# Kernel tuning notes

Measured on AMD Instinct MI355X. Metric: run time of the kernel, lower is better.

## Reference

```python
import jax, jax.numpy as jnp
from jax import lax

D_MODEL = 2048
BATCH = 4
SEQ = 2048
DEPTH = 4
DEC_BATCH = 16
DEC_SEQ = 64
PAST_LEN = 4096


CONV_DIM = D_MODEL // 4
CONV_WIDTH = 31
POOL_DIM = D_MODEL // 4
POOL_WINDOWS = (2, 4, 8, 16)
POOL_GROUPS = len(POOL_WINDOWS)
POOL_GROUP_DIM = POOL_DIM // POOL_GROUPS
POOL_MAX = max(POOL_WINDOWS)
RWKV_DIM = D_MODEL // 2
HEAD_SIZE = 64
RWKV_HEADS = RWKV_DIM // HEAD_SIZE
DECAY_LORA = 64
AAA_LORA = 64
GATE_LORA = 64
RWKV_PROJ = 3 * RWKV_DIM + DECAY_LORA + AAA_LORA + GATE_LORA
MIX_DIM = CONV_DIM + POOL_DIM + RWKV_DIM
IN_PROJ = 2 * CONV_DIM + POOL_DIM + RWKV_PROJ
D_FF = -(-(8 * D_MODEL) // (3 * 256)) * 256

RMS_EPS = 1e-6
LN_EPS = 1e-5
GN_EPS = 64e-5


def rms_norm(x, g):
    xf = x.astype(jnp.float32)
    y = xf * lax.rsqrt(jnp.mean(xf * xf, axis=-1, keepdims=True) + RMS_EPS)
    return (y * g.astype(jnp.float32)).astype(x.dtype)


def conv_mixer(z, hist, conv_w, conv_b, ln_g, ln_b):
    val, gate = jnp.split(z, 2, axis=-1)
    u = val * jax.nn.sigmoid(gate)
    u_pad = jnp.concatenate([hist.astype(u.dtype), u], axis=1)
    h = lax.conv_general_dilated(u_pad, conv_w[:, None, :].astype(u.dtype), window_strides=(1,),
                                 padding='VALID', dimension_numbers=('NWC', 'WIO', 'NWC'),
                                 feature_group_count=CONV_DIM) + conv_b
    hf = h.astype(jnp.float32)
    mu = jnp.mean(hf, axis=-1, keepdims=True)
    var = jnp.mean(jnp.square(hf - mu), axis=-1, keepdims=True)
    hn = (hf - mu) * lax.rsqrt(var + LN_EPS) * ln_g.astype(jnp.float32) + ln_b.astype(jnp.float32)
    out = jax.nn.silu(hn).astype(z.dtype)
    return out, u_pad[:, -(CONV_WIDTH - 1):]


def pool_mixer(p, hist, start_pos, pool_w, pool_scale):
    B, L, _ = p.shape
    p_pad = jnp.concatenate([hist.astype(p.dtype), p], axis=1)
    pf = p_pad.astype(jnp.float32)
    csum = jnp.concatenate([jnp.zeros_like(pf[:, :1]), jnp.cumsum(pf, axis=1)], axis=1)
    end = csum[:, POOL_MAX:]
    pos = start_pos + jnp.arange(L)
    means = []
    for gi, w in enumerate(POOL_WINDOWS):
        sl = slice(gi * POOL_GROUP_DIM, (gi + 1) * POOL_GROUP_DIM)
        begin = csum[:, POOL_MAX - w:POOL_MAX - w + L, sl]
        cnt = jnp.minimum(w, pos + 1).astype(jnp.float32)[None, :, None]
        means.append((end[..., sl] - begin) / cnt)
    d = (jnp.concatenate(means, axis=-1) - pf[:, POOL_MAX - 1:]).astype(p.dtype)
    d = jnp.einsum('blgc,gcd->blgd', d.reshape(B, L, POOL_GROUPS, POOL_GROUP_DIM), pool_w)
    out = d.reshape(B, L, POOL_DIM) * pool_scale
    return out, p_pad[:, -(POOL_MAX - 1):]


def rwkv_mixer(q, shift_prev, wkv_state, mu, w0, w_up, a0, a_up, g_up, k_k, k_a, r_k, gn_g, gn_b):
    B, L, _ = q.shape
    H, N = RWKV_HEADS, HEAD_SIZE
    f32 = jnp.float32
    q_prev = jnp.concatenate([shift_prev.astype(q.dtype), q[:, :-1]], axis=1)
    qs = q + (q_prev - q) * mu
    c0 = 3 * RWKV_DIM
    r, k, v, w_lo, a_lo, g_lo = jnp.split(
        qs, [RWKV_DIM, 2 * RWKV_DIM, c0, c0 + DECAY_LORA, c0 + DECAY_LORA + AAA_LORA], axis=-1)
    w = -jax.nn.softplus(-(w0 + jnp.tanh(w_lo) @ w_up).astype(f32)) - 0.5
    decay = jnp.exp(-jnp.exp(w))
    a = jax.nn.sigmoid((a0 + a_lo @ a_up).astype(f32))
    g = jax.nn.sigmoid(g_lo) @ g_up
    hd = lambda t: t.astype(f32).reshape(B, L, H, N)
    r, k, v, decay, a = hd(r), hd(k), hd(v), hd(decay), hd(a)
    kk = k * k_k.astype(f32).reshape(H, N)
    kk = kk * lax.rsqrt(jnp.maximum(jnp.sum(kk * kk, axis=-1, keepdims=True), 1e-24))
    k = k * (1.0 + (a - 1.0) * k_a.astype(f32).reshape(H, N))

    def step(S, inp):
        r_t, w_t, k_t, v_t, kk_t, a_t = inp
        sa = jnp.einsum('bhij,bhj->bhi', S, -kk_t)
        S = (S * w_t[:, :, None, :] + sa[..., None] * (kk_t * a_t)[:, :, None, :]
             + v_t[..., None] * k_t[:, :, None, :])
        return S, jnp.einsum('bhij,bhj->bhi', S, r_t)

    xs = tuple(jnp.moveaxis(t, 1, 0) for t in (r, decay, k, v, kk, a))
    S_final, y = lax.scan(step, wkv_state.astype(f32), xs)
    y = jnp.moveaxis(y, 0, 1)
    ym = jnp.mean(y, axis=-1, keepdims=True)
    yv = jnp.mean(jnp.square(y - ym), axis=-1, keepdims=True)
    yn = (y - ym) * lax.rsqrt(yv + GN_EPS) * gn_g.astype(f32).reshape(H, N) + gn_b.astype(f32).reshape(H, N)
    bonus = jnp.sum(r * k * r_k.astype(f32), axis=-1, keepdims=True) * v
    out = (yn + bonus).reshape(B, L, RWKV_DIM).astype(q.dtype) * g
    return out, q[:, -1:], S_final


def trunk(x, cache_conv, cache_pool, state_shift, state_wkv, start_pos,
          norm_mix, w_in, conv_w, conv_b, conv_ln_g, conv_ln_b, pool_w, pool_scale,
          shift_mu, decay_w0, decay_up, iclr_a0, iclr_up, gate_up, k_k, k_a, r_k, gn_g, gn_b,
          w_out, norm_ffn, ffn_gate, ffn_up, ffn_down, norm_final):
    conv_list, pool_list, shift_list, wkv_list = [], [], [], []
    for l in range(DEPTH):
        h = rms_norm(x, norm_mix[l])
        z = h @ w_in[l]
        z_conv, z_pool, z_rwkv = jnp.split(z, [2 * CONV_DIM, 2 * CONV_DIM + POOL_DIM], axis=-1)
        o_conv, c_new = conv_mixer(z_conv, cache_conv[l], conv_w[l], conv_b[l], conv_ln_g[l], conv_ln_b[l])
        o_pool, p_new = pool_mixer(z_pool, cache_pool[l], start_pos, pool_w[l], pool_scale[l])
        o_rwkv, s_new, S_new = rwkv_mixer(z_rwkv, state_shift[l], state_wkv[l], shift_mu[l], decay_w0[l],
                                          decay_up[l], iclr_a0[l], iclr_up[l], gate_up[l], k_k[l], k_a[l],
                                          r_k[l], gn_g[l], gn_b[l])
        x = x + jnp.concatenate([o_conv, o_pool, o_rwkv], axis=-1) @ w_out[l]
        h = rms_norm(x, norm_ffn[l])
        x = x + (jax.nn.silu(h @ ffn_gate[l]) * (h @ ffn_up[l])) @ ffn_down[l]
        conv_list.append(c_new)
        pool_list.append(p_new)
        shift_list.append(s_new)
        wkv_list.append(S_new)
    y = rms_norm(x, norm_final)
    return (y, jnp.stack(conv_list), jnp.stack(pool_list), jnp.stack(shift_list), jnp.stack(wkv_list))


def setup_inputs(seed: int = 0) -> dict:
    key = jax.random.key(seed)
    ks = iter(jax.random.split(key, 40))
    nrm = lambda shape, s: jax.random.normal(next(ks), shape, jnp.float32) * s
    uni = lambda shape, lo, hi: jax.random.uniform(next(ks), shape, jnp.float32, lo, hi)
    H, N = RWKV_HEADS, HEAD_SIZE
    return {
        'x_prompt': nrm((BATCH, SEQ, D_MODEL), 1.0),
        'x_sample': nrm((DEC_BATCH, DEC_SEQ, D_MODEL), 1.0),
        'cache_conv': nrm((DEPTH, DEC_BATCH, CONV_WIDTH - 1, CONV_DIM), 0.5),
        'cache_pool': nrm((DEPTH, DEC_BATCH, POOL_MAX - 1, POOL_DIM), 1.0),
        'state_shift': nrm((DEPTH, DEC_BATCH, 1, RWKV_PROJ), 1.0),
        'state_wkv': nrm((DEPTH, DEC_BATCH, H, N, N), 0.5),
        'norm_mix': 1.0 + nrm((DEPTH, D_MODEL), 0.05),
        'w_in': nrm((DEPTH, D_MODEL, IN_PROJ), D_MODEL ** -0.5),
        'conv_w': nrm((DEPTH, CONV_WIDTH, CONV_DIM), CONV_WIDTH ** -0.5),
        'conv_b': nrm((DEPTH, CONV_DIM), 0.02),
        'conv_ln_g': 1.0 + nrm((DEPTH, CONV_DIM), 0.05),
        'conv_ln_b': nrm((DEPTH, CONV_DIM), 0.02),
        'pool_w': nrm((DEPTH, POOL_GROUPS, POOL_GROUP_DIM, POOL_GROUP_DIM), POOL_GROUP_DIM ** -0.5),
        'pool_scale': uni((DEPTH, POOL_DIM), 0.5, 1.5),
        'shift_mu': uni((DEPTH, RWKV_PROJ), 0.0, 1.0),
        'decay_w0': uni((DEPTH, RWKV_DIM), -5.0, 1.0),
        'decay_up': nrm((DEPTH, DECAY_LORA, RWKV_DIM), 0.1),
        'iclr_a0': nrm((DEPTH, RWKV_DIM), 0.1),
        'iclr_up': nrm((DEPTH, AAA_LORA, RWKV_DIM), AAA_LORA ** -0.5),
        'gate_up': nrm((DEPTH, GATE_LORA, RWKV_DIM), GATE_LORA ** -0.5),
        'k_k': 0.85 + nrm((DEPTH, RWKV_DIM), 0.05),
        'k_a': 1.0 + nrm((DEPTH, RWKV_DIM), 0.05),
        'r_k': nrm((DEPTH, H, N), 0.1),
        'gn_g': 1.0 + nrm((DEPTH, RWKV_DIM), 0.05),
        'gn_b': nrm((DEPTH, RWKV_DIM), 0.02),
        'w_out': nrm((DEPTH, MIX_DIM, D_MODEL), MIX_DIM ** -0.5),
        'norm_ffn': 1.0 + nrm((DEPTH, D_MODEL), 0.05),
        'ffn_gate': nrm((DEPTH, D_MODEL, D_FF), D_MODEL ** -0.5),
        'ffn_up': nrm((DEPTH, D_MODEL, D_FF), D_MODEL ** -0.5),
        'ffn_down': nrm((DEPTH, D_FF, D_MODEL), D_FF ** -0.5),
        'norm_final': 1.0 + nrm((D_MODEL,), 0.05),
    }


def reference(x_prompt, x_sample, cache_conv, cache_pool, state_shift, state_wkv,
              norm_mix, w_in, conv_w, conv_b, conv_ln_g, conv_ln_b, pool_w, pool_scale,
              shift_mu, decay_w0, decay_up, iclr_a0, iclr_up, gate_up, k_k, k_a, r_k, gn_g, gn_b,
              w_out, norm_ffn, ffn_gate, ffn_up, ffn_down, norm_final):
    weights = (norm_mix, w_in, conv_w, conv_b, conv_ln_g, conv_ln_b, pool_w, pool_scale,
               shift_mu, decay_w0, decay_up, iclr_a0, iclr_up, gate_up, k_k, k_a, r_k, gn_g, gn_b,
               w_out, norm_ffn, ffn_gate, ffn_up, ffn_down, norm_final)
    bp = x_prompt.shape[0]
    dt = x_prompt.dtype
    zc = jnp.zeros((DEPTH, bp, CONV_WIDTH - 1, CONV_DIM), dt)
    zp = jnp.zeros((DEPTH, bp, POOL_MAX - 1, POOL_DIM), dt)
    zs = jnp.zeros((DEPTH, bp, 1, RWKV_PROJ), dt)
    zw = jnp.zeros((DEPTH, bp, RWKV_HEADS, HEAD_SIZE, HEAD_SIZE), jnp.float32)
    y_prompt, p_conv, p_pool, p_shift, p_wkv = trunk(x_prompt, zc, zp, zs, zw, 0, *weights)
    y_sample, s_conv, s_pool, s_shift, s_wkv = trunk(x_sample, cache_conv, cache_pool, state_shift,
                                                     state_wkv, PAST_LEN, *weights)
    return (y_prompt, y_sample, p_conv, p_pool, p_shift, p_wkv, s_conv, s_pool, s_shift, s_wkv)
```

## Files before the change

### kernel.hip

```cpp
#include <hip/hip_runtime.h>
#include <hip/hip_cooperative_groups.h>
#include <cstdio>
#include <cstdint>
namespace cg = cooperative_groups;

namespace pg8 {
#define PG8_LAS __attribute__((address_space(3)))
typedef unsigned short bf16_t;
typedef short bf16x8 __attribute__((ext_vector_type(8)));
typedef float f32x4 __attribute__((ext_vector_type(4)));
typedef unsigned u32x4 __attribute__((ext_vector_type(4)));
constexpr int BM = 256, BK = 64, HALF = 128, HTB = HALF * BK * 2  , STAGE_BYTES = 8 * HTB, NXCD = 8, WGM = 8;

__host__ __device__ __forceinline__ int lds_byte(int r, int c) { const int st = (r >> 4) * 2 + (c >> 5), rr = r & 15, cc = c & 31, ob = rr * 64 + cc * 2; return st * 1024 + (ob ^ (((ob >> 9) & 1) << 5)); }
__host__ __device__ __forceinline__ void stage_rc(int b, int& R, int& C) { const int st = b / 1024, sb = b % 1024, swz = sb ^ (((sb >> 9) & 1) << 5); R = (st >> 1) * 16 + swz / 64; C = (st & 1) * 32 + (swz % 64) / 2; }
__host__ __device__ __forceinline__ int perm32(int rho) { const int n = rho >> 4, i = rho & 15; return 8 * (i >> 2) + 4 * n + (i & 3); }

struct Unit { int pm, pn, k0, nt, part; };
struct Gemm { const bf16_t* A; const bf16_t* Bt; int M, N, K; };

struct StaticOrder {
    int nM, nN, nwg, G, c, ntfull;
    __host__ __device__ void init(int M, int N, int K, int G_, int c_) { nM = M / BM; nN = N / BM; nwg = nM * nN; G = G_; c = c_; ntfull = K / BK; }
    __host__ __device__ __forceinline__ bool next(int i, Unit& u) const {
// ... 292 lines not shown
constexpr size_t O_POOL_P = O_CONV_P + (size_t)DEPTH * 4 * 30 * 512;
constexpr size_t O_SHIFT_P = O_POOL_P + (size_t)DEPTH * 4 * 15 * 512;
constexpr size_t O_WKV_P = O_SHIFT_P + (size_t)DEPTH * 4 * RP;
constexpr size_t O_CONV_S = O_WKV_P + (size_t)DEPTH * 4 * NH * 4096;
constexpr size_t O_POOL_S = O_CONV_S + (size_t)DEPTH * 16 * 30 * 512;
constexpr size_t O_SHIFT_S = O_POOL_S + (size_t)DEPTH * 16 * 15 * 512;
constexpr size_t O_WKV_S = O_SHIFT_S + (size_t)DEPTH * 16 * RP;
constexpr size_t O_END = O_WKV_S + (size_t)DEPTH * 16 * NH * 4096;
constexpr size_t WS_POOLW = 131072;
constexpr size_t WS_UPS = 262144;
constexpr size_t WS_WIN = 1u << 20;
constexpr size_t WS_WOUT = WS_WIN + (size_t)NZ * D * 2;
constexpr size_t WS_WGU = WS_WOUT + (size_t)D * D * 2;
constexpr size_t WS_WDN = WS_WGU + (size_t)NGU * D * 2;
constexpr size_t WS_X = WS_WDN + (size_t)D * FF * 2;
constexpr size_t WS_XN = WS_X + (size_t)T * D * 4;
constexpr size_t WS_MIX = WS_XN + (size_t)T * D * 2;
constexpr size_t WS_Z = WS_MIX + (size_t)T * D * 2;
constexpr size_t WS_ACT = WS_Z;
constexpr size_t WS_SC = WS_Z + (size_t)T * NZ * 4;
constexpr size_t WS_PART = WS_SC;
constexpr size_t WS_Y = WS_SC + (size_t)T * NH * SCR * 4;
constexpr size_t WS_G = WS_Y + (size_t)T * RD * 4;
constexpr size_t WS_RK = WS_G + (size_t)T * RD * 4;
constexpr int NC = 16, CL = 128;
constexpr size_t WS_PQ = WS_RK + (size_t)T * NH * 4;
constexpr size_t WS_S0 = WS_PQ + (size_t)64 * NC * 2 * 4096 * 4;
constexpr size_t WS_GB = WS_S0 + (size_t)64 * NC * 4096 * 4;
constexpr size_t WS_END = WS_GB + (size_t)TP * RD * 4;
static_assert((size_t)T * FF * 2 <= (size_t)T * NZ * 4, "act overlay fits in z");
constexpr int LDS_BYTES = 147456;

#ifndef REP_PREP
#define REP_PREP 1
#endif
#ifndef REP_POOL
#define REP_POOL 1
#endif
#ifndef REP_CONV
#define REP_CONV 1
#endif
#ifndef REP_P1
#define REP_P1 1
#endif
#ifndef REP_CB
#define REP_CB 1
#endif
#ifndef REP_MIXA
#define REP_MIXA 1
#endif
#ifndef REP_SCAN
#define REP_SCAN 1
#endif
#ifndef REP_POST
#define REP_POST 1
#endif
#ifndef REP_CVT
#define REP_CVT 1
#endif
#ifdef NO_SYNC
#define GSYNC() __syncthreads()
#else
#define GSYNC() do { int w_ = wave0; asm volatile("" : "+s"(w_)); xcd_barrier(xbar, w_ * 64 + (int)__builtin_amdgcn_mbcnt_hi(~0u, __builtin_amdgcn_mbcnt_lo(~0u, (unsigned)launder_v(0)))); } while (0)
#endif
struct Params { const float* in[31]; float* out; unsigned char* ws; };
typedef const __attribute__((address_space(4))) Params* KP;
__device__ __forceinline__ KP kargs() { KP k = (KP)__builtin_amdgcn_kernarg_segment_ptr(); asm volatile("" : "+s"(k)); return k; }
__device__ __forceinline__ int launder_v(int v) { asm volatile("" : "+v"(v)); return v; }
#define PH_BEGIN() KP kp = kargs(); int wave_ = wave0; asm volatile("" : "+s"(wave_)); const int wave = wave_; const int lane = (int)__builtin_amdgcn_mbcnt_hi(~0u, __builtin_amdgcn_mbcnt_lo(~0u, (unsigned)launder_v(0))); const int tid = wave * 64 + lane; \
    const int nb = gridDim.x, bid = blockIdx.x, gw = bid * NWAVES + wave, ngw = nb * NWAVES; unsigned char* const ws = kp->ws; (void)lane; (void)wave; (void)gw; (void)ngw; (void)ws; (void)nb; (void)bid

__device__ __forceinline__ float wave_sum(float v) {
#pragma unroll
    for (int o = 1; o < 64; o <<= 1) v += __shfl_xor(v, o);
    return v;
}
__device__ __forceinline__ unsigned f2bf(float f) { unsigned u = __builtin_bit_cast(unsigned, f); return (u + 0x7fffu + ((u >> 16) & 1u)) >> 16; }
__device__ __forceinline__ unsigned pk2(float lo, float hi) { return f2bf(lo) | (f2bf(hi) << 16); }
__device__ __forceinline__ float sigm(float x) { return 1.0f / (1.0f + __expf(-x)); }

__device__ __forceinline__ void transpose_item(const float* W, int K, int N, bf16* WT, int mode, LAS float* scr, int item, int lane) {
    const int nblk = N / 32, kb = item / nblk, nb = item % nblk, k0 = 64 * kb, n0 = 32 * nb;
    const int drow0 = (mode == 0) ? n0 : ((n0 >> 7) * 256 + (n0 & 127) + (mode == 2 ? 128 : 0));
#pragma unroll 8
    for (int i = 0; i < 32; ++i) { const int kk = 2 * i + (lane >> 5); scr[kk * 33 + (lane & 31)] = W[(size_t)(k0 + kk) * N + n0 + (lane & 31)]; }
    asm volatile("s_waitcnt lgkmcnt(0)" ::: "memory");
    const int c = lane & 7;
#pragma unroll
    for (int j = 0; j < 4; ++j) { const int n = (lane >> 3) + 8 * j; const LAS float* s = scr + (8 * c) * 33 + n;
        u32x4 o; o.x = pk2(s[0 * 33], s[1 * 33]); o.y = pk2(s[2 * 33], s[3 * 33]); o.z = pk2(s[4 * 33], s[5 * 33]); o.w = pk2(s[6 * 33], s[7 * 33]);
        *(u32x4*)(WT + (size_t)(drow0 + n) * K + k0 + 8 * c) = o; }
    asm volatile("s_waitcnt lgkmcnt(0)" ::: "memory");
}
__device__ __forceinline__ void convert_weights(KP kp, int l, LAS unsigned char* lds, int gw, int ngw, int wave, int lane) {
    LAS float* scr = (LAS float*)(lds + wave * 16384);
    unsigned char* ws = kp->ws;
    bf16* WIN = (bf16*)(ws + WS_WIN); bf16* WOUT = (bf16*)(ws + WS_WOUT); bf16* WGU = (bf16*)(ws + WS_WGU); bf16* WDN = (bf16*)(ws + WS_WDN);
    constexpr int I_IN = (D / 64) * (NIN / 32), I_OUT = (D / 64) * (D / 32), I_G = (D / 64) * (FF / 32), I_D = (FF / 64) * (D / 32);
    constexpr int I_P = 4 * 8, I_U = 3 * 32;
    constexpr int NITEMS = I_IN + I_OUT + 2 * I_G + I_D + I_P + I_U;
    for (int it = gw; it < NITEMS; it += ngw) {
        int r = it;
        if (r < I_IN) { transpose_item(kp->in[7] + (size_t)l * D * NIN, D, NIN, WIN, 0, scr, r, lane); continue; } r -= I_IN;
        if (r < I_OUT) { transpose_item(kp->in[25] + (size_t)l * D * D, D, D, WOUT, 0, scr, r, lane); continue; } r -= I_OUT;
        if (r < I_G) { transpose_item(kp->in[27] + (size_t)l * D * FF, D, FF, WGU, 1, scr, r, lane); continue; } r -= I_G;
        if (r < I_G) { transpose_item(kp->in[28] + (size_t)l * D * FF, D, FF, WGU, 2, scr, r, lane); continue; } r -= I_G;
        if (r < I_D) { transpose_item(kp->in[29] + (size_t)l * FF * D, FF, D, WDN, 0, scr, r, lane); continue; } r -= I_D;
        if (r < I_P) { const int g = r >> 3; transpose_item(kp->in[12] + (size_t)((l * 4 + g) * 128) * 128, 128, 128, (bf16*)(ws + WS_POOLW) + (size_t)g * 128 * 128, 0, scr, r & 7, lane); continue; } r -= I_P;
        { const int m = r >> 5; const float* src = (m == 0 ? kp->in[16] : (m == 1 ? kp->in[18] : kp->in[19])) + (size_t)l * 64 * RD;
          transpose_item(src, 64, RD, (bf16*)(ws + WS_UPS) + (size_t)m * RD * 64, 0, scr, r & 31, lane); }
    }
    { const unsigned z = (unsigned)launder_v(0); for (int e = gw * 64 + lane; e < 16384; e += ngw * 64) ((u32x4*)(WIN + (size_t)NIN * D))[e] = (u32x4){z, z, z, z}; }
}
__device__ __forceinline__ void norm_rows(const float* sa, const float* sb, const float* g, float* xcopy, bf16* xn, float* fout, const float* part, int gw, int ngw, int lane) {
    for (int m = gw; m < T; m += ngw) {
        const float* row = (m < TP) ? sa + (size_t)m * D : sb + (size_t)(m - TP) * D;
        f32x4 v[8]; float ss = 0.f;
#pragma unroll
        for (int j = 0; j < 8; ++j) v[j] = ((const f32x4*)row)[lane + 64 * j];
        if (part && m >= TP) {
#pragma unroll
            for (int k = 0; k < 8; ++k)
#pragma unroll
                for (int j = 0; j < 8; ++j) v[j] += ((const f32x4*)(part + ((size_t)k * 1024 + (m - TP)) * D))[lane + 64 * j];
#pragma unroll
            for (int j = 0; j < 8; ++j) ((f32x4*)(const_cast<float*>(sb) + (size_t)(m - TP) * D))[lane + 64 * j] = v[j];
        }
#pragma unroll
        for (int j = 0; j < 8; ++j) ss += (v[j].x * v[j].x + v[j].y * v[j].y) + (v[j].z * v[j].z + v[j].w * v[j].w);
        const float rinv = 1.0f / sqrtf(wave_sum(ss) * (1.0f / D) + RMS_EPS);
#pragma unroll
        for (int j = 0; j < 8; ++j) {
            if (xcopy) ((f32x4*)(xcopy + (size_t)m * D))[lane + 64 * j] = v[j];
            const f32x4 gj = ((const f32x4*)g)[lane + 64 * j];
            const f32x4 y = v[j] * rinv * gj;
            if (xn) { u32x2 o; o.x = pk2(y.x, y.y); o.y = pk2(y.z, y.w); ((u32x2*)(xn + (size_t)m * D))[lane + 64 * j] = o; }
            if (fout) ((f32x4*)(fout + (size_t)m * D))[lane + 64 * j] = y;
        }
    }
}

__device__ __forceinline__ void conv_item(KP kp, int l, int item, LAS float* lds, int tid_in) {
    const int tid = launder_v(tid_in);
    const float* Z = (const float*)(kp->ws + WS_Z); bf16* MIX = (bf16*)(kp->ws + WS_MIX);
    const int t0 = item * 32;
    int s, tau0, Ls; bool prompt;
    if (t0 < TP) { s = t0 >> 11; tau0 = t0 & 2047; Ls = 2048; prompt = true; } else { s = (t0 - TP) >> 6; tau0 = (t0 - TP) & 63; Ls = 64; prompt = false; }
    const int c = tid;
    const float* cw = kp->in[8] + (size_t)l * 31 * 512;
    float w[31];
#pragma unroll
    for (int j = 0; j < 31; ++j) w[j] = cw[j * 512 + c];
    const float bias = kp->in[9][l * 512 + c];
    float acc[32];
#pragma unroll
    for (int i = 0; i < 32; ++i) acc[i] = bias;
    const bool first = (tau0 == 0), lastit = (tau0 + 32 == Ls);
    float* oc = prompt ? kp->out + O_CONV_P + (size_t)((l * 4 + s) * 30) * 512 : kp->out + O_CONV_S + (size_t)((l * 16 + s) * 30) * 512;
    const float* cc = kp->in[2] + (size_t)((l * 16 + s) * 30) * 512;
#pragma unroll
    for (int ii = 0; ii < 62; ++ii) {
        float u;
        if (ii < 30 && first) { u = prompt ? 0.f : cc[ii * 512 + c]; }
        else { const float* zr = Z + (size_t)(t0 + ii - 30) * NZ; const float val = zr[c], gate = zr[512 + c]; u = val * sigm(gate); }
        if (ii >= 32 && lastit) oc[(ii - 32) * 512 + c] = u;
#pragma unroll
        for (int oi = 0; oi < 32; ++oi) { const int j = ii - oi; if (j >= 0 && j <= 30) acc[oi] += w[j] * u; }
    }
#pragma unroll
    for (int oi = 0; oi < 32; ++oi) lds[oi * 512 + c] = acc[oi];
    __syncthreads();
    const int wave = tid >> 6, lane = tid & 63;
    const f32x4 g0 = *(const f32x4*)(kp->in[10] + l * 512 + lane * 8), g1 = *(const f32x4*)(kp->in[10] + l * 512 + lane * 8 + 4);
    const f32x4 b0 = *(const f32x4*)(kp->in[11] + l * 512 + lane * 8), b1 = *(const f32x4*)(kp->in[11] + l * 512 + lane * 8 + 4);
#pragma unroll
    for (int q = 0; q < 4; ++q) {
        const int oi = wave * 4 + q;
        f32x4 a = *(const LAS f32x4*)(lds + oi * 512 + lane * 8), b = *(const LAS f32x4*)(lds + oi * 512 + lane * 8 + 4);
        const float mean = wave_sum((a.x + a.y) + (a.z + a.w) + (b.x + b.y) + (b.z + b.w)) * (1.0f / 512.0f);
        a = a - mean; b = b - mean;
        const float var = wave_sum((a.x * a.x + a.y * a.y) + (a.z * a.z + a.w * a.w) + (b.x * b.x + b.y * b.y) + (b.z * b.z + b.w * b.w)) * (1.0f / 512.0f);
        const float rstd = 1.0f / sqrtf(var + LN_EPS);
        a = a * rstd * g0 + b0; b = b * rstd * g1 + b1;
        float o[8] = {a.x, a.y, a.z, a.w, b.x, b.y, b.z, b.w};
#pragma unroll
        for (int k = 0; k < 8; ++k) o[k] = o[k] * sigm(o[k]);
        u32x4 wv; wv.x = pk2(o[0], o[1]); wv.y = pk2(o[2], o[3]); wv.z = pk2(o[4], o[5]); wv.w = pk2(o[6], o[7]);
        *(u32x4*)(MIX + (size_t)(t0 + oi) * D + lane * 8) = wv;
    }
    __syncthreads();
}
__device__ __forceinline__ void pool_item(KP kp, int l, int item, LAS unsigned char* ldsb, int tid_in) {
    const int tid = launder_v(tid_in);
    const float* Z = (const float*)(kp->ws + WS_Z); bf16* MIX = (bf16*)(kp->ws + WS_MIX);
    LAS float* pp = (LAS float*)ldsb;
    LAS bf16* db = (LAS bf16*)(ldsb + 47 * 512 * 4);
    const int t0 = item * 32;
    int s, tau0, Ls; bool prompt;
    if (t0 < TP) { s = t0 >> 11; tau0 = t0 & 2047; Ls = 2048; prompt = true; } else { s = (t0 - TP) >> 6; tau0 = (t0 - TP) & 63; Ls = 64; prompt = false; }
    const int c = tid;
    const bool first = (tau0 == 0), lastit = (tau0 + 32 == Ls);
    float* op = prompt ? kp->out + O_POOL_P + (size_t)((l * 4 + s) * 15) * 512 : kp->out + O_POOL_S + (size_t)((l * 16 + s) * 15) * 512;
    const float* cp = kp->in[3] + (size_t)((l * 16 + s) * 15) * 512;
#pragma unroll 16
    for (int ii = 0; ii < 47; ++ii) {
        float val;
        if (ii < 15 && first) val = prompt ? 0.f : cp[ii * 512 + c];
        else val = Z[(size_t)(t0 + ii - 15) * NZ + 1024 + c];
        pp[ii * 512 + c] = val;
        if (ii >= 32 && lastit) op[(ii - 32) * 512 + c] = val;
    }
    const int gi = c >> 7, w = 2 << gi;
    for (int oi = 0; oi < 32; ++oi) {
        float sum = 0.f;
        for (int k = 0; k < w; ++k) sum += pp[(oi + 15 - k) * 512 + c];
        const int cnt = prompt ? min(w, tau0 + oi + 1) : w;
        const float d = sum / (float)cnt - pp[(oi + 15) * 512 + c];
        db[oi * 520 + c] = (bf16)f2bf(d);
    }
    __syncthreads();
    const int lane = tid & 63, wave = tid >> 6, n16 = lane & 15, q = lane >> 4, g = wave >> 1, nh = wave & 1;
    const bf16* WT = (const bf16*)(kp->ws + WS_POOLW) + (size_t)g * 128 * 128;
    bfx8 Bf[4][4];
#pragma unroll
    for (int nt = 0; nt < 4; ++nt)
#pragma unroll
        for (int ks = 0; ks < 4; ++ks) Bf[nt][ks] = *(const bfx8*)(WT + (size_t)(nh * 64 + nt * 16 + n16) * 128 + ks * 32 + q * 8);
    float scale[4];
#pragma unroll
    for (int nt = 0; nt < 4; ++nt) scale[nt] = kp->in[13][l * 512 + g * 128 + nh * 64 + nt * 16 + n16];
#pragma unroll
    for (int mt = 0; mt < 2; ++mt) {
        bfx8 Af[4];
#pragma unroll
        for (int ks = 0; ks < 4; ++ks) Af[ks] = *(const LAS bfx8*)(db + (mt * 16 + n16) * 520 + g * 128 + ks * 32 + q * 8);
        f32x4 acc[4];
#pragma unroll
        for (int nt = 0; nt < 4; ++nt) { acc[nt] = (f32x4){0.f, 0.f, 0.f, 0.f};
#pragma unroll
            for (int ks = 0; ks < 4; ++ks) acc[nt] = __builtin_amdgcn_mfma_f32_16x16x32_bf16(Af[ks], Bf[nt][ks], acc[nt], 0, 0, 0); }
#pragma unroll
        for (int nt = 0; nt < 4; ++nt)
#pragma unroll
            for (int r = 0; r < 4; ++r) MIX[(size_t)(t0 + mt * 16 + 4 * q + r) * D + 512 + g * 128 + nh * 64 + nt * 16 + n16] = (bf16)f2bf(acc[nt][r] * scale[nt]);
    }
    __syncthreads();
}
__device__ __forceinline__ float rowsum16(float v) { v += __shfl_xor(v, 1); v += __shfl_xor(v, 2); v += __shfl_xor(v, 4); v += __shfl_xor(v, 8); return v; }
__device__ __forceinline__ void prep_item(KP kp, int l, int item, LAS unsigned char* ldsb, int tid_in) {
    const int tid = launder_v(tid_in);
// ... 81 lines not shown
    }
    __syncthreads();
}

__device__ __forceinline__ void sc_issue(f32x4 (&r)[4], const LAS f32x4* o, int c) {
    if (c < 4) {
#pragma unroll
        for (int i = 0; i < 4; ++i) r[i] = o[16 + 4 * c + i];
    } else { const int j = c - 4; r[0] = o[j]; r[1] = o[32 + j]; r[2] = o[48 + j]; r[3] = o[64 + j]; }
}
template <int MODE>
__device__ __forceinline__ void scan_run(const float* SC, int tg0, int nsteps, int h, LAS float* wl  , int lane,
                                         const float* Sinit, float* Y, float* GB, float* Sout, float* PQout) {
    constexpr int GS = 4, NCH = 20;
    f32x2 S[32];
    f32x2 P[(MODE == 3) ? 32 : 1];
    if (MODE == 3) {
        const int ln = launder_v(lane);
#pragma unroll
        for (int j = 0; j < 32; ++j) { S[j] = (f32x2){0.f, 0.f}; P[j] = (f32x2){(2 * j == ln) ? 1.f : 0.f, (2 * j + 1 == ln) ? 1.f : 0.f}; }
    } else {
#pragma unroll
        for (int j = 0; j < 16; ++j) { const f32x4 v = ((const f32x4*)(Sinit + lane * 64))[j]; S[2 * j] = (f32x2){v.x, v.y}; S[2 * j + 1] = (f32x2){v.z, v.w}; }
    }
#define SC_STAGE(g, buf) do { _Pragma("unroll") for (int s_ = 0; s_ < GS; ++s_) { const float* rec_ = SC + ((size_t)(tg0 + (g) * GS + s_) * NH + h) * SCR + lane; \
        _Pragma("unroll") for (int k_ = 0; k_ < 6; ++k_) __builtin_amdgcn_global_load_lds((const unsigned*)(rec_ + k_ * 64), (LAS unsigned*)(wl + ((buf) * GS + s_) * SCR + k_ * 64), 4, 0, 0); } } while (0)
    SC_STAGE(0, 0);
    const int ngroups = nsteps / GS;
    for (int g = 0; g < ngroups; ++g) {
        asm volatile("s_waitcnt vmcnt(0)" ::: "memory");
        if (g + 1 < ngroups) SC_STAGE(g + 1, (g + 1) & 1);
        const LAS float* wb = wl + (g & 1) * GS * SCR;
        f32x4 R[4][4];
#pragma unroll
        for (int q = 0; q < 3; ++q) sc_issue(R[q & 3], (const LAS f32x4*)(wb + (q / NCH) * SCR), q % NCH);
        __builtin_amdgcn_sched_barrier(0);
#pragma unroll
        for (int s = 0; s < GS; ++s) {
            f32x2 d2a = (f32x2){0.f, 0.f}, y2a = (f32x2){0.f, 0.f};
            f32x2 e2a = (f32x2){0.f, 0.f}, g2a = (f32x2){0.f, 0.f};
            f32x2 sa2 = (f32x2){0.f, 0.f}, sp2 = (f32x2){0.f, 0.f};
            const float vs = wb[s * SCR + 320 + lane];
            const f32x2 v2 = (f32x2){vs, vs};
#pragma unroll
            for (int c = 0; c < NCH; ++c) {
                const int q = s * NCH + c, qn = q + 3;
                if (qn < GS * NCH) sc_issue(R[qn & 3], (const LAS f32x4*)(wb + (qn / NCH) * SCR), qn % NCH);
                __builtin_amdgcn_sched_barrier(0);
                f32x4 (&r)[4] = R[q & 3];
                if (c < 4) {
#pragma unroll
                    for (int i = 0; i < 4; ++i) { const int j = 4 * c + i; d2a += S[2 * j] * (f32x2){r[i].x, r[i].y}; d2a += S[2 * j + 1] * (f32x2){r[i].z, r[i].w};
                        if (MODE == 3) { e2a += P[2 * j] * (f32x2){r[i].x, r[i].y}; e2a += P[2 * j + 1] * (f32x2){r[i].z, r[i].w}; } }
                    if (c == 3) { const f32x2 d2 = d2a; const float sa = -(d2.x + d2.y); sa2 = (f32x2){sa, sa};
                        if (MODE == 3) { const f32x2 e2 = e2a; const float sp = -(e2.x + e2.y); sp2 = (f32x2){sp, sp}; } }
                } else {
                    const int j = c - 4;
                    f32x2 t0 = v2 * (f32x2){r[2].x, r[2].y}; t0 = sa2 * (f32x2){r[1].x, r[1].y} + t0; S[2 * j] = S[2 * j] * (f32x2){r[0].x, r[0].y} + t0;
                    f32x2 t1 = v2 * (f32x2){r[2].z, r[2].w}; t1 = sa2 * (f32x2){r[1].z, r[1].w} + t1; S[2 * j + 1] = S[2 * j + 1] * (f32x2){r[0].z, r[0].w} + t1;
                    y2a += S[2 * j] * (f32x2){r[3].x, r[3].y}; y2a += S[2 * j + 1] * (f32x2){r[3].z, r[3].w};
                    if (MODE == 3) {
                        const f32x2 u0 = sp2 * (f32x2){r[1].x, r[1].y}, u1 = sp2 * (f32x2){r[1].z, r[1].w};
                        P[2 * j] = P[2 * j] * (f32x2){r[0].x, r[0].y} + u0; P[2 * j + 1] = P[2 * j + 1] * (f32x2){r[0].z, r[0].w} + u1;
                        g2a += P[2 * j] * (f32x2){r[3].x, r[3].y}; g2a += P[2 * j + 1] * (f32x2){r[3].z, r[3].w};
                    }
                }
                __builtin_amdgcn_sched_barrier(0);
            }
            { const f32x2 y2 = y2a; Y[(size_t)(tg0 + g * GS + s) * RD + h * 64 + lane] = y2.x + y2.y; }
            if (MODE == 3) { const f32x2 g2 = g2a; GB[(size_t)(tg0 + g * GS + s) * RD + h * 64 + lane] = g2.x + g2.y; }
        }
        asm volatile("s_waitcnt lgkmcnt(0)" ::: "memory");
    }
#undef SC_STAGE
    if (MODE == 3) {
#pragma unroll
        for (int j = 0; j < 16; ++j) { ((f32x4*)PQout)[j * 64 + lane] = (f32x4){P[2 * j].x, P[2 * j].y, P[2 * j + 1].x, P[2 * j + 1].y};
                                       ((f32x4*)(PQout + 4096))[j * 64 + lane] = (f32x4){S[2 * j].x, S[2 * j].y, S[2 * j + 1].x, S[2 * j + 1].y}; }
    } else {
#pragma unroll
        for (int j = 0; j < 16; ++j) ((f32x4*)(Sout + lane * 64))[j] = (f32x4){S[2 * j].x, S[2 * j].y, S[2 * j + 1].x, S[2 * j + 1].y};
    }
}
__device__ __forceinline__ void ycorr_task(const float* GB, float* Y, const float* S0q  , int tg0, int h, int lane) {
    const int n = lane & 15, kq = lane >> 4;
    float Bv[4][16];
#pragma unroll
    for (int nt = 0; nt < 4; ++nt)
#pragma unroll
        for (int ks = 0; ks < 16; ++ks) Bv[nt][ks] = S0q[(size_t)(ks * 64 + nt * 16 + n) * 4 + kq];
#pragma unroll 1
    for (int mt = 0; mt < CL / 16; ++mt) {
        const float* grow = GB + (size_t)(tg0 + mt * 16 + n) * RD + h * 64 + kq;
        float Av[16];
#pragma unroll
        for (int ks = 0; ks < 16; ++ks) Av[ks] = grow[ks * 4];
        f32x4 acc[4];
#pragma unroll
        for (int nt = 0; nt < 4; ++nt) acc[nt] = (f32x4){0.f, 0.f, 0.f, 0.f};
#pragma unroll
        for (int ks = 0; ks < 16; ++ks)
#pragma unroll
            for (int nt = 0; nt < 4; ++nt) acc[nt] = __builtin_amdgcn_mfma_f32_16x16x4f32(Av[ks], Bv[nt][ks], acc[nt], 0, 0, 0);
#pragma unroll
        for (int nt = 0; nt < 4; ++nt)
#pragma unroll
            for (int r = 0; r < 4; ++r) { float* yp = Y + (size_t)(tg0 + mt * 16 + 4 * kq + r) * RD + h * 64 + nt * 16 + n; *yp += acc[nt][r]; }
    }
}
__device__ __forceinline__ void combine_chain(const float* PQ, float* S0, float* Sfin, LAS unsigned char* lds, int tid, int wave, int lane) {
    LAS f32x4* pl = (LAS f32x4*)lds;
    LAS f32x4* xch = (LAS f32x4*)(lds + 16384);
    f32x2 S[32];
#pragma unroll
    for (int j = 0; j < 32; ++j) S[j] = (f32x2){0.f, 0.f};
    const int n4a = 2 * wave, n4b = 2 * wave + 1;
    const f32x4* Pc = (const f32x4*)PQ;
    f32x4 p0 = Pc[tid], p1 = Pc[tid + 512];
    for (int c = 0; c < NC; ++c) {
        const f32x4* Qc = (const f32x4*)(PQ + (size_t)(c * 2 + 1) * 4096);
        pl[tid] = p0; pl[tid + 512] = p1;
        f32x4 na = Qc[n4a * 64 + lane], nb = Qc[n4b * 64 + lane];
        if (c + 1 < NC) { const f32x4* Pn = (const f32x4*)(PQ + (size_t)((c + 1) * 2) * 4096); p0 = Pn[tid]; p1 = Pn[tid + 512]; }
        __syncthreads();
        f32x2 a0 = (f32x2){na.x, na.y}, a1 = (f32x2){na.z, na.w}, b0 = (f32x2){nb.x, nb.y}, b1 = (f32x2){nb.z, nb.w};
#pragma unroll
        for (int j = 0; j < 32; ++j) {
            const f32x4 pa0 = pl[n4a * 64 + 2 * j], pb0 = pl[n4b * 64 + 2 * j], pa1 = pl[n4a * 64 + 2 * j + 1], pb1 = pl[n4b * 64 + 2 * j + 1];
            const f32x2 s0 = (f32x2){S[j].x, S[j].x}, s1 = (f32x2){S[j].y, S[j].y};
            a0 += s0 * (f32x2){pa0.x, pa0.y}; a1 += s0 * (f32x2){pa0.z, pa0.w}; b0 += s0 * (f32x2){pb0.x, pb0.y}; b1 += s0 * (f32x2){pb0.z, pb0.w};
            a0 += s1 * (f32x2){pa1.x, pa1.y}; a1 += s1 * (f32x2){pa1.z, pa1.w}; b0 += s1 * (f32x2){pb1.x, pb1.y}; b1 += s1 * (f32x2){pb1.z, pb1.w};
            if ((j & 1) == 1) __builtin_amdgcn_sched_barrier(0);
        }
        na = (f32x4){a0.x, a0.y, a1.x, a1.y}; nb = (f32x4){b0.x, b0.y, b1.x, b1.y};
        if (c + 1 < NC) {
            xch[n4a * 64 + lane] = na; xch[n4b * 64 + lane] = nb;
            f32x4* So = (f32x4*)(S0 + (size_t)(c + 1) * 4096);
            So[n4a * 64 + lane] = na; So[n4b * 64 + lane] = nb;
            __syncthreads();
#pragma unroll
            for (int j = 0; j < 16; ++j) { const f32x4 v = xch[j * 64 + lane]; S[2 * j] = (f32x2){v.x, v.y}; S[2 * j + 1] = (f32x2){v.z, v.w}; }
        } else {
            *(f32x4*)(Sfin + lane * 64 + 8 * wave) = na; *(f32x4*)(Sfin + lane * 64 + 8 * wave + 4) = nb;
        }
        __syncthreads();
    }
}
__device__ __forceinline__ void post_rows(KP kp, int l, int gw, int ngw, int lane) {
    const float* SC = (const float*)(kp->ws + WS_SC); const float* Y = (const float*)(kp->ws + WS_Y); const float* G = (const float*)(kp->ws + WS_G); const float* RK = (const float*)(kp->ws + WS_RK);
    bf16* MIX = (bf16*)(kp->ws + WS_MIX);
    for (int it = gw; it < T * NH; it += ngw) {
        const int t = it >> 4, h = it & 15, c = h * 64 + lane;
        const float y = Y[(size_t)t * RD + c];
        const float mean = wave_sum(y) * (1.0f / 64.0f);
        const float d = y - mean;
        const float var = wave_sum(d * d) * (1.0f / 64.0f);
        const float yn = d * (1.0f / sqrtf(var + GN_EPS)) * kp->in[23][l * RD + c] + kp->in[24][l * RD + c];
        const float v = SC[((size_t)t * NH + h) * SCR + 320 + lane];
        const float o = (yn + RK[it] * v) * G[(size_t)t * RD + c];
        MIX[(size_t)t * D + 1024 + c] = (bf16)f2bf(o);
    }
}

__global__ void __launch_bounds__(NTHR, 2) fwd_mega(Params p) {
    extern __shared__ __attribute__((aligned(16))) unsigned char lds_raw[];
    LAS unsigned char* lds = (LAS unsigned char*)lds_raw;
    const int wave0 = __builtin_amdgcn_readfirstlane((int)threadIdx.x >> 6);
    volatile LAS unsigned* MISC = (volatile LAS unsigned*)(lds + 131072);
    if (threadIdx.x < 16) MISC[threadIdx.x] = 0u;
    __syncthreads();
    const XcdBarrier xbar = xcd_barrier_post((unsigned*)p.ws + 4096, MISC, (int)threadIdx.x);
    cg::this_grid().sync();

#pragma unroll 1
    for (int l = 0; l < DEPTH; ++l) {
        for (int rep = 0; rep < REP_CVT; ++rep) { PH_BEGIN();
#ifndef NO_CVT
          convert_weights(kp, l, lds, gw, ngw, wave, lane);
#endif
#ifndef NO_NORM
          float* X = (float*)(ws + WS_X); bf16* XN = (bf16*)(ws + WS_XN);
          if (l == 0) norm_rows(kp->in[0], kp->in[1], kp->in[6], X, XN, nullptr, nullptr, gw, ngw, lane);
          else norm_rows(X, X + (size_t)TP * D, kp->in[6] + l * D, nullptr, XN, nullptr, (const float*)(ws + WS_PART), gw, ngw, lane);
#endif
        }
        GSYNC();
#ifndef NO_GEMM1
        { PH_BEGIN(); pg8::Gemm g{(const bf16*)(ws + WS_XN), (const bf16*)(ws + WS_WIN), T, NZ, D}; pg8::StaticOrder S; S.init(T, NZ, D, nb, bid); pg8::EpiStoreF32 E{(float*)(ws + WS_Z), NZ};
          pg8::gemm_phase<pg8::EpiStoreF32, pg8::StaticOrder, true, true>(lds, g, S, E, tid); }
#endif
        GSYNC();
        for (int rep = 0; rep < REP_MIXA; ++rep) { PH_BEGIN();
          if (rep) __syncthreads();
          for (int it = bid; it < 1152; it += nb) {
#ifndef NO_PREP
            if (it < 576) _Pragma("unroll 1") for (int r_ = 0; r_ < REP_PREP; ++r_) prep_item(kp, l, it, lds, tid);
#endif
#ifndef NO_POOL
            if (it >= 576 && it < 864) _Pragma("unroll 1") for (int r_ = 0; r_ < REP_POOL; ++r_) pool_item(kp, l, it - 576, lds, tid);
#endif
#ifndef NO_CONV
            if (it >= 864) _Pragma("unroll 1") for (int r_ = 0; r_ < REP_CONV; ++r_) conv_item(kp, l, it - 864, (LAS float*)lds, tid);
#endif
          }
        }
        GSYNC();
#ifndef NO_SCAN
        for (int rep = 0; rep < REP_SCAN; ++rep) {
        if (rep) GSYNC();
        for (int rp = 0; rp < REP_P1; ++rp) { PH_BEGIN();
            const float* SC = (const float*)(ws + WS_SC); float* Y = (float*)(ws + WS_Y); float* PQ = (float*)(ws + WS_PQ); float* GB = (float*)(ws + WS_GB);
            LAS float* wl = (LAS float*)(lds + wave * 12288);
            for (int task = wave * nb + bid; task < 64 * NC + 256; task += NWAVES * nb) {
                if (task < 64 * NC) {
                    const int ch = task / NC, c = task % NC, s = ch >> 4, h = ch & 15;
                    scan_run<3>(SC, s * 2048 + c * CL, CL, h, wl, lane, nullptr, Y, GB, nullptr, PQ + (size_t)((ch * NC + c) * 2) * 4096);
                } else {
                    const int ch = task - 64 * NC, b = ch >> 4, h = ch & 15;
                    scan_run<1>(SC, TP + b * 64, 64, h, wl, lane, kp->in[5] + (size_t)((l * 16 + b) * NH + h) * 4096, Y, nullptr, kp->out + O_WKV_S + (size_t)((l * 16 + b) * NH + h) * 4096, nullptr);
                }
            }
        }
        GSYNC();
        for (int rp = 0; rp < REP_CB; ++rp) { PH_BEGIN();
            for (int ch = bid; ch < 64; ch += nb) { const int s = ch >> 4, h = ch & 15;
                combine_chain((const float*)(ws + WS_PQ) + (size_t)ch * NC * 2 * 4096, (float*)(ws + WS_S0) + (size_t)ch * NC * 4096, kp->out + O_WKV_P + (size_t)((l * 4 + s) * NH + h) * 4096, lds, tid, wave, lane); }
        }
        GSYNC();
        { PH_BEGIN();
            const float* GB = (const float*)(ws + WS_GB); float* Y = (float*)(ws + WS_Y); const float* S0 = (const float*)(ws + WS_S0);
            for (int task = wave * nb + bid; task < 64 * (NC - 1); task += NWAVES * nb) {
                const int ch = task / (NC - 1), c = 1 + task % (NC - 1), s = ch >> 4, h = ch & 15;
                ycorr_task(GB, Y, S0 + (size_t)(ch * NC + c) * 4096, s * 2048 + c * CL, h, lane);
            }
        }
        }
#endif
        GSYNC();
#ifndef NO_POST
        for (int rep = 0; rep < REP_POST; ++rep) { PH_BEGIN(); post_rows(kp, l, gw, ngw, lane); }
#endif
        GSYNC();
#ifndef NO_GEMM2
        { PH_BEGIN(); pg8::Gemm g{(const bf16*)(ws + WS_MIX), (const bf16*)(ws + WS_WOUT), T, D, D}; pg8::TailOrder S; S.init(D, D, nb, bid); pg8::EpiResAdd E{(float*)(ws + WS_X), D, (float*)(ws + WS_PART)};
          pg8::gemm_phase<pg8::EpiResAdd, pg8::TailOrder, true, true>(lds, g, S, E, tid); }
#endif
        GSYNC();
#ifndef NO_NORM
        { PH_BEGIN(); float* X = (float*)(ws + WS_X); norm_rows(X, X + (size_t)TP * D, kp->in[26] + l * D, nullptr, (bf16*)(ws + WS_XN), nullptr, (const float*)(ws + WS_PART), gw, ngw, lane); }
#endif
        GSYNC();
#ifndef NO_GEMM3
        { PH_BEGIN(); pg8::Gemm g{(const bf16*)(ws + WS_XN), (const bf16*)(ws + WS_WGU), T, NGU, D}; pg8::StaticOrder S; S.init(T, NGU, D, nb, bid); pg8::EpiSwiGLU E{(bf16*)(ws + WS_ACT), FF};
          pg8::gemm_phase<pg8::EpiSwiGLU, pg8::StaticOrder, true, true>(lds, g, S, E, tid); }
#endif
        GSYNC();
#ifndef NO_GEMM4
        { PH_BEGIN(); pg8::Gemm g{(const bf16*)(ws + WS_ACT), (const bf16*)(ws + WS_WDN), T, D, FF}; pg8::TailOrder S; S.init(D, FF, nb, bid); pg8::EpiResAdd E{(float*)(ws + WS_X), D, (float*)(ws + WS_PART)};
          pg8::gemm_phase<pg8::EpiResAdd, pg8::TailOrder, true, true>(lds, g, S, E, tid); }
#endif
        GSYNC();
    }
#ifndef NO_NORM
    { PH_BEGIN(); float* X = (float*)(ws + WS_X); norm_rows(X, X + (size_t)TP * D, kp->in[30], nullptr, nullptr, kp->out + O_Y, (const float*)(ws + WS_PART), gw, ngw, lane); }
#endif
}

extern "C" void kernel_launch(void* const* d_in, const int* in_sizes, int n_in, void* d_out, int out_size, void* d_ws, size_t ws_size, hipStream_t stream) {
    static int grid = 0;
    if (grid == 0) {
        if (n_in != 31 || (size_t)out_size != O_END || ws_size < WS_END) { fprintf(stderr, "kernel_launch: unexpected shapes: n_in %d out %d ws %zu (need %zu)\n", n_in, out_size, ws_size, (size_t)WS_END); grid = -1; return; }
        int dev = 0, cus = 0, per_cu = 0;
        hipGetDevice(&dev);
        hipDeviceGetAttribute(&cus, hipDeviceAttributeMultiprocessorCount, dev);
        if (hipFuncSetAttribute((const void*)fwd_mega, hipFuncAttributeMaxDynamicSharedMemorySize, LDS_BYTES) != hipSuccess) { fprintf(stderr, "kernel_launch: hipFuncSetAttribute failed\n"); grid = -1; return; }
        hipOccupancyMaxActiveBlocksPerMultiprocessor(&per_cu, (const void*)fwd_mega, NTHR, LDS_BYTES);
        (void)hipGetLastError();
        if (per_cu < 1) { fprintf(stderr, "kernel_launch: occupancy query says %d blocks per CU\n", per_cu); per_cu = 1; }
        grid = cus * 1;
    }
    if (grid < 0) return;
    Params p{};
    for (int i = 0; i < 31; ++i) p.in[i] = (const float*)d_in[i];
    p.out = (float*)d_out; p.ws = (unsigned char*)d_ws;
    if (hipMemsetAsync(d_ws, 0, 65536, stream) != hipSuccess) { fprintf(stderr, "kernel_launch: memset failed\n"); return; }
    void* args[] = {&p};
    hipError_t e = hipLaunchCooperativeKernel((const void*)fwd_mega, dim3(grid), dim3(NTHR), args, LDS_BYTES, stream);
    if (e != hipSuccess) fprintf(stderr, "cooperative launch failed: %s (grid %d)\n", hipGetErrorString(e), grid);
}
```

Measured before the change: 6.741 ms.

## Fuse WKV chunk correction with group-norm post pass; batch loads in conv and transpose

Merges the chunked-scan Y correction (MFMA with the carried state) with the per-row group-norm, bonus term and gate post-processing into one task. It writes bf16 MIX directly, which removes the separate post_rows phase, a grid sync and the read-modify-write of Y. Correction and post work are split into 64-row halves so the pass has more tasks. Separately, the weight transpose and the depthwise conv prefetch their global loads into register arrays before use, to expose more memory-level parallelism. This raises register pressure and assumes CL is 128 with a fixed chunk count.

Result: faster. 6.188 ms (-8.2%).

```diff
diff --git a/kernel.hip b/kernel.hip
--- a/kernel.hip
+++ b/kernel.hip
@@ -398,8 +398,11 @@
 __device__ __forceinline__ void transpose_item(const float* W, int K, int N, bf16* WT, int mode, LAS float* scr, int item, int lane) {
     const int nblk = N / 32, kb = item / nblk, nb = item % nblk, k0 = 64 * kb, n0 = 32 * nb;
     const int drow0 = (mode == 0) ? n0 : ((n0 >> 7) * 256 + (n0 & 127) + (mode == 2 ? 128 : 0));
-#pragma unroll 8
-    for (int i = 0; i < 32; ++i) { const int kk = 2 * i + (lane >> 5); scr[kk * 33 + (lane & 31)] = W[(size_t)(k0 + kk) * N + n0 + (lane & 31)]; }
+    float wv[32];
+#pragma unroll
+    for (int i = 0; i < 32; ++i) { const int kk = 2 * i + (lane >> 5); wv[i] = W[(size_t)(k0 + kk) * N + n0 + (lane & 31)]; }
+#pragma unroll
+    for (int i = 0; i < 32; ++i) { const int kk = 2 * i + (lane >> 5); scr[kk * 33 + (lane & 31)] = wv[i]; }
     asm volatile("s_waitcnt lgkmcnt(0)" ::: "memory");
     const int c = lane & 7;
 #pragma unroll
@@ -475,13 +478,19 @@
     float* oc = prompt ? kp->out + O_CONV_P + (size_t)((l * 4 + s) * 30) * 512 : kp->out + O_CONV_S + (size_t)((l * 16 + s) * 30) * 512;
     const float* cc = kp->in[2] + (size_t)((l * 16 + s) * 30) * 512;
 #pragma unroll
-    for (int ii = 0; ii < 62; ++ii) {
-        float u;
-        if (ii < 30 && first) { u = prompt ? 0.f : cc[ii * 512 + c]; }
-        else { const float* zr = Z + (size_t)(t0 + ii - 30) * NZ; const float val = zr[c], gate = zr[512 + c]; u = val * sigm(gate); }
-        if (ii >= 32 && lastit) oc[(ii - 32) * 512 + c] = u;
-#pragma unroll
-        for (int oi = 0; oi < 32; ++oi) { const int j = ii - oi; if (j >= 0 && j <= 30) acc[oi] += w[j] * u; }
+    for (int hf = 0; hf < 2; ++hf) {
+        float pv[31], pg[31];
+#pragma unroll
+        for (int k = 0; k < 31; ++k) { const int ii = hf * 31 + k;
+            if (ii < 30 && first) { pv[k] = prompt ? 0.f : cc[ii * 512 + c]; pg[k] = 0.f; }
+            else { const float* zr = Z + (size_t)(t0 + ii - 30) * NZ; pv[k] = zr[c]; pg[k] = zr[512 + c]; } }
+#pragma unroll
+        for (int k = 0; k < 31; ++k) { const int ii = hf * 31 + k;
+            const float u = (ii < 30 && first) ? pv[k] : pv[k] * sigm(pg[k]);
+            if (ii >= 32 && lastit) oc[(ii - 32) * 512 + c] = u;
+#pragma unroll
+            for (int oi = 0; oi < 32; ++oi) { const int j = ii - oi; if (j >= 0 && j <= 30) acc[oi] += w[j] * u; }
+        }
     }
 #pragma unroll
     for (int oi = 0; oi < 32; ++oi) lds[oi * 512 + c] = acc[oi];
@@ -729,30 +738,51 @@
         for (int j = 0; j < 16; ++j) ((f32x4*)(Sout + lane * 64))[j] = (f32x4){S[2 * j].x, S[2 * j].y, S[2 * j + 1].x, S[2 * j + 1].y};
     }
 }
-__device__ __forceinline__ void ycorr_task(const float* GB, float* Y, const float* S0q  , int tg0, int h, int lane) {
+template <int NMT>
+__device__ __forceinline__ void ypost_task(KP kp, int l, const float* S0q  , int tg0, int h, int lane) {
+    const float* GB = (const float*)(kp->ws + WS_GB); const float* Y = (const float*)(kp->ws + WS_Y); const float* SC = (const float*)(kp->ws + WS_SC);
+    const float* G = (const float*)(kp->ws + WS_G); const float* RK = (const float*)(kp->ws + WS_RK); bf16* MIX = (bf16*)(kp->ws + WS_MIX);
     const int n = lane & 15, kq = lane >> 4;
     float Bv[4][16];
-#pragma unroll
-    for (int nt = 0; nt < 4; ++nt)
-#pragma unroll
-        for (int ks = 0; ks < 16; ++ks) Bv[nt][ks] = S0q[(size_t)(ks * 64 + nt * 16 + n) * 4 + kq];
+    if (S0q) {
+#pragma unroll
+        for (int nt = 0; nt < 4; ++nt)
+#pragma unroll
+            for (int ks = 0; ks < 16; ++ks) Bv[nt][ks] = S0q[(size_t)(ks * 64 + nt * 16 + n) * 4 + kq];
+    }
+    float gng[4], gnb[4];
+#pragma unroll
+    for (int nt = 0; nt < 4; ++nt) { gng[nt] = kp->in[23][l * RD + h * 64 + nt * 16 + n]; gnb[nt] = kp->in[24][l * RD + h * 64 + nt * 16 + n]; }
 #pragma unroll 1
-    for (int mt = 0; mt < CL / 16; ++mt) {
-        const float* grow = GB + (size_t)(tg0 + mt * 16 + n) * RD + h * 64 + kq;
+    for (int mt = 0; mt < NMT; ++mt) {
+        const int tb = tg0 + mt * 16;
         float Av[16];
-#pragma unroll
-        for (int ks = 0; ks < 16; ++ks) Av[ks] = grow[ks * 4];
-        f32x4 acc[4];
-#pragma unroll
-        for (int nt = 0; nt < 4; ++nt) acc[nt] = (f32x4){0.f, 0.f, 0.f, 0.f};
-#pragma unroll
-        for (int ks = 0; ks < 16; ++ks)
-#pragma unroll
-            for (int nt = 0; nt < 4; ++nt) acc[nt] = __builtin_amdgcn_mfma_f32_16x16x4f32(Av[ks], Bv[nt][ks], acc[nt], 0, 0, 0);
-#pragma unroll
-        for (int nt = 0; nt < 4; ++nt)
-#pragma unroll
-            for (int r = 0; r < 4; ++r) { float* yp = Y + (size_t)(tg0 + mt * 16 + 4 * kq + r) * RD + h * 64 + nt * 16 + n; *yp += acc[nt][r]; }
+        if (S0q) { const float* grow = GB + (size_t)(tb + n) * RD + h * 64 + kq;
+#pragma unroll
+            for (int ks = 0; ks < 16; ++ks) Av[ks] = grow[ks * 4]; }
+        f32x4 acc[4]; float vv[4][4], gg[4][4], rk[4];
+#pragma unroll
+        for (int r = 0; r < 4; ++r) { const int t = tb + 4 * kq + r; rk[r] = RK[t * NH + h];
+#pragma unroll
+            for (int nt = 0; nt < 4; ++nt) { acc[nt][r] = Y[(size_t)t * RD + h * 64 + nt * 16 + n]; vv[nt][r] = SC[((size_t)t * NH + h) * SCR + 320 + nt * 16 + n]; gg[nt][r] = G[(size_t)t * RD + h * 64 + nt * 16 + n]; } }
+        if (S0q) {
+#pragma unroll
+            for (int ks = 0; ks < 16; ++ks)
+#pragma unroll
+                for (int nt = 0; nt < 4; ++nt) acc[nt] = __builtin_amdgcn_mfma_f32_16x16x4f32(Av[ks], Bv[nt][ks], acc[nt], 0, 0, 0);
+        }
+#pragma unroll
+        for (int r = 0; r < 4; ++r) {
+            const int t = tb + 4 * kq + r;
+            const float mean = rowsum16((acc[0][r] + acc[1][r]) + (acc[2][r] + acc[3][r])) * (1.0f / 64.0f);
+            float d[4], qq = 0.f;
+#pragma unroll
+            for (int nt = 0; nt < 4; ++nt) { d[nt] = acc[nt][r] - mean; qq += d[nt] * d[nt]; }
+            const float rstd = 1.0f / sqrtf(rowsum16(qq) * (1.0f / 64.0f) + GN_EPS);
+#pragma unroll
+            for (int nt = 0; nt < 4; ++nt) { const float o = ((d[nt] * rstd * gng[nt] + gnb[nt]) + rk[r] * vv[nt][r]) * gg[nt][r];
+                MIX[(size_t)t * D + 1024 + h * 64 + nt * 16 + n] = (bf16)f2bf(o); }
+        }
     }
 }
 __device__ __forceinline__ void combine_chain(const float* PQ, float* S0, float* Sfin, LAS unsigned char* lds, int tid, int wave, int lane) {
@@ -875,17 +905,14 @@
         }
         GSYNC();
         { PH_BEGIN();
-            const float* GB = (const float*)(ws + WS_GB); float* Y = (float*)(ws + WS_Y); const float* S0 = (const float*)(ws + WS_S0);
-            for (int task = wave * nb + bid; task < 64 * (NC - 1); task += NWAVES * nb) {
-                const int ch = task / (NC - 1), c = 1 + task % (NC - 1), s = ch >> 4, h = ch & 15;
-                ycorr_task(GB, Y, S0 + (size_t)(ch * NC + c) * 4096, s * 2048 + c * CL, h, lane);
+            const float* S0 = (const float*)(ws + WS_S0);
+            for (int u = wave * nb + bid; u < 2048 + 256; u += NWAVES * nb) {
+                if (u < 2048) { const int task = u >> 1, hf = u & 1, ch = task / NC, c = task % NC, s = ch >> 4, h = ch & 15;
+                    ypost_task<4>(kp, l, c == 0 ? nullptr : S0 + (size_t)(ch * NC + c) * 4096, s * 2048 + c * CL + hf * 64, h, lane); }
+                else { const int ch = u - 2048, b = ch >> 4, h = ch & 15; ypost_task<4>(kp, l, nullptr, TP + b * 64, h, lane); }
             }
         }
         }
-#endif
-        GSYNC();
-#ifndef NO_POST
-        for (int rep = 0; rep < REP_POST; ++rep) { PH_BEGIN(); post_rows(kp, l, gw, ngw, lane); }
 #endif
         GSYNC();
 #ifndef NO_GEMM2
```
